# Kernel optimization log

Hardware: AMD Instinct MI355X
Metric: run time of the kernel (lower is better)

The kernel has to match this reference:

```python
import math
import jax
import jax.numpy as jnp
from jax import lax

D_MODEL = 1024
BATCH = 8
SEQ = 4096
DEPTH = 2

GRID_W = 64
CTX_LEN = 256
EPS = 1e-6
W_LRU = 256
LRU_BLOCKS = 4
LRU_BLK = W_LRU // LRU_BLOCKS
CONV_W = 4
LRU_C = 8.0
W_S5 = 256
S5_H = 16
S5_G = W_S5 // S5_H
S5_P = 64
DA_HEADS = 4
DA_DH = 64
DA_DV = 2 * DA_DH
W_DA = DA_HEADS * DA_DV
MIX_W = W_LRU + W_S5 + W_DA
SIDE_W = W_LRU + W_S5 + 2 * W_DA
IN_W = 2 * SIDE_W
SPLIT4 = (W_LRU, W_LRU + W_S5, W_LRU + W_S5 + W_DA)
Q_BLOCK = 128
ROPE_BASE = 10000.0
ROPE_F = DA_DH // 4


F32 = jnp.float32


def rms_norm(x, g):
    xf = x.astype(F32)
    y = xf * lax.rsqrt(jnp.mean(xf * xf, axis=-1, keepdims=True) + EPS)
    return (y * g.astype(F32)).astype(x.dtype)


def centred_dwconv(u, w, b):
    left = CONV_W // 2
    y = lax.conv_general_dilated(u, w.astype(u.dtype)[:, None, :], window_strides=(1,),
                                 padding=[(left, CONV_W - 1 - left)],
                                 dimension_numbers=('NWC', 'WIO', 'NWC'),
                                 feature_group_count=u.shape[-1])
    return y + b.astype(u.dtype)


def real_linear_op(e1, e2):
    a1, b1 = e1
    a2, b2 = e2
    return a1 * a2, a2 * b1 + b2


def complex_linear_op(e1, e2):
    ar1, ai1, br1, bi1 = e1
    ar2, ai2, br2, bi2 = e2
    return (ar1 * ar2 - ai1 * ai2, ar1 * ai2 + ai1 * ar2,
            ar2 * br1 - ai2 * bi1 + br2, ar2 * bi1 + ai2 * br1 + bi2)


def real_scan(a, b, h0, reverse):
    if h0 is not None:
        idx = a.shape[1] - 1 if reverse else 0
        b = b.at[:, idx].add(a[:, idx] * h0)
    _, h = lax.associative_scan(real_linear_op, (a, b), reverse=reverse, axis=1)
    return h


def block_diag(xb, w):
    y = jnp.einsum('btnc,ncd->btnd', xb, w.astype(F32))
    return y.reshape(xb.shape[0], xb.shape[1], -1)


def rglru_scans(u, conv_w, conv_b, wa, ba, wx, bx, lam, h0):
    bsz, t, _ = u.shape
    xc = centred_dwconv(u, conv_w, conv_b).astype(F32)
    xb = xc.reshape(bsz, t, LRU_BLOCKS, LRU_BLK)
    hs = []
    for d in range(2):
        gate_r = jax.nn.sigmoid(block_diag(xb, wa[d]) + ba[d].astype(F32))
        gate_i = jax.nn.sigmoid(block_diag(xb, wx[d]) + bx[d].astype(F32))
        log_a = -LRU_C * gate_r * jax.nn.softplus(-lam[d].astype(F32))
        a = jnp.exp(log_a)
        b = jnp.sqrt(-jnp.expm1(2.0 * log_a)) * (gate_i * xc)
        hs.append(real_scan(a, b, None if h0 is None else h0[d], reverse=(d == 1)))
    return hs


def s5_discretise(lam_re, lam_im, log_dt, b_re, b_im):
    lam_re = lam_re.astype(F32)
    lam_im = lam_im.astype(F32)
    dt = jnp.exp(log_dt.astype(F32))[:, None]
    mag = jnp.exp(lam_re * dt)
    ang = lam_im * dt
    ab_re = mag * jnp.cos(ang)
    ab_im = mag * jnp.sin(ang)
    nr = ab_re - 1.0
    ni = ab_im
    den = lam_re * lam_re + lam_im * lam_im
    cf_re = ((nr * lam_re + ni * lam_im) / den)[..., None]
    cf_im = ((ni * lam_re - nr * lam_im) / den)[..., None]
    b_re = b_re.astype(F32)
    b_im = b_im.astype(F32)
    return ab_re, ab_im, cf_re * b_re - cf_im * b_im, cf_re * b_im + cf_im * b_re


def s5_scan(u, disc, h0, reverse):
    ab_re, ab_im, bb_re, bb_im = disc
    bsz, t, _ = u.shape
    ug = u.astype(F32).reshape(bsz, t, S5_G, S5_H)
    bu_re = jnp.einsum('btgh,gph->btgp', ug, bb_re)
    bu_im = jnp.einsum('btgh,gph->btgp', ug, bb_im)
    if h0 is not None:
        idx = t - 1 if reverse else 0
        h_re, h_im = h0
        bu_re = bu_re.at[:, idx].add(ab_re * h_re - ab_im * h_im)
        bu_im = bu_im.at[:, idx].add(ab_re * h_im + ab_im * h_re)
    a_re = jnp.broadcast_to(ab_re, bu_re.shape)
    a_im = jnp.broadcast_to(ab_im, bu_im.shape)
    _, _, s_re, s_im = lax.associative_scan(complex_linear_op, (a_re, a_im, bu_re, bu_im),
                                            reverse=reverse, axis=1)
    return s_re, s_im


def final_state(states, reverse):
    idx = 0 if reverse else -1
    return states[0][:, idx], states[1][:, idx]


def s5_output(u, states, c_re, c_im, d_skip, w_glu, b_glu):
    uf = u.astype(F32)
    bsz, t, _ = u.shape
    y = d_skip.astype(F32) * uf
    for d in range(2):
        s_re, s_im = states[d]
        r = (jnp.einsum('btgp,ghp->btgh', s_re, c_re[d].astype(F32))
             - jnp.einsum('btgp,ghp->btgh', s_im, c_im[d].astype(F32)))
        y = y + r.reshape(bsz, t, W_S5)
    z = jax.nn.gelu(y)
    return z * jax.nn.sigmoid(z @ w_glu.astype(F32) + b_glu.astype(F32))


def rot_half(x, ang):
    f = ang.shape[-1]
    cos = jnp.cos(ang).astype(x.dtype)[:, None, None, :]
    sin = jnp.sin(ang).astype(x.dtype)[:, None, None, :]
    x1, x2 = x[..., :f], x[..., f:]
    return jnp.concatenate([x1 * cos - x2 * sin, x2 * cos + x1 * sin], axis=-1)


def rope_axial(x, ang_row, ang_col):
    half = x.shape[-1] // 2
    return jnp.concatenate([rot_half(x[..., :half], ang_row), rot_half(x[..., half:], ang_col)], axis=-1)


def diff_softmax_attend(q, k, v, lam):
    s = jnp.einsum('bqhmd,bkhmd->bhmqk', q, k).astype(F32) * (DA_DH ** -0.5)
    p = jax.nn.softmax(s, axis=-1)
    w = p[:, :, 0] - lam * p[:, :, 1]
    return jnp.einsum('bhqk,bkhe->bqhe', w.astype(v.dtype), v)


def latent_diff_attention(q, k_all, v_all, lam):
    bsz, t = q.shape[:2]
    nb = t // Q_BLOCK
    qb = jnp.moveaxis(q.reshape(bsz, nb, Q_BLOCK, DA_HEADS, 2, DA_DH), 1, 0)
    ob = lax.map(lambda qq: diff_softmax_attend(qq, k_all, v_all, lam), qb)
    return jnp.moveaxis(ob, 0, 1).reshape(bsz, t, DA_HEADS, DA_DV)


def combine_branches(h_lru, s5_st, u_s5, o_att, g_lru, g_s5, g_att,
                     c_re, c_im, d_skip, w_glu, b_glu, da_g, lam_init, w_out):
    dtype = g_lru.dtype
    bsz, t, _ = g_lru.shape
    y_a = (h_lru[0] + h_lru[1]) * jax.nn.silu(g_lru.astype(F32))
    y_s = s5_output(u_s5, s5_st, c_re, c_im, d_skip, w_glu, b_glu) * jax.nn.silu(g_s5.astype(F32))
    o = rms_norm(o_att, da_g).astype(F32) * (1.0 - lam_init)
    y_d = o.reshape(bsz, t, W_DA) * jax.nn.silu(g_att.astype(F32))
    y = jnp.concatenate([y_a.astype(dtype), y_s.astype(dtype), y_d.astype(dtype)], axis=-1)
    return y @ w_out


def setup_inputs(seed: int = 0) -> dict:
    key = jax.random.key(seed)
    ks = iter(jax.random.split(key, 32))
    L, D = DEPTH, D_MODEL

    def nrm(shape, scale):
        return scale * jax.random.normal(next(ks), shape, F32)

    x = nrm((BATCH, SEQ, D), 1.0)
    c = nrm((BATCH, D), 1.0)
    ctx = nrm((BATCH, CTX_LEN, D), 1.0)
    c_ctx = nrm((D,), 1.0)
    norm_g = 1.0 + nrm((L, D), 0.02)
    w_mod = nrm((L, D, 3 * D), 0.5 * D ** -0.5)
    b_mod = nrm((L, 3 * D), 0.02)
    w_in = nrm((L, D, IN_W), D ** -0.5)
    w_out = nrm((L, MIX_W, D), MIX_W ** -0.5)
    lru_conv_w = nrm((L, CONV_W, W_LRU), CONV_W ** -0.5)
    lru_conv_b = nrm((L, W_LRU), 0.02)
    lru_wa = nrm((L, 2, LRU_BLOCKS, LRU_BLK, LRU_BLK), LRU_BLK ** -0.5)
    lru_ba = nrm((L, 2, W_LRU), 0.02)
    lru_wx = nrm((L, 2, LRU_BLOCKS, LRU_BLK, LRU_BLK), LRU_BLK ** -0.5)
    lru_bx = nrm((L, 2, W_LRU), 0.02)
    a_pow = jax.random.uniform(next(ks), (L, 2, W_LRU), F32, 0.9, 0.999)
    a0 = a_pow ** (1.0 / LRU_C)
    lru_lam = jnp.log(a0) - jnp.log1p(-a0)
    s5_lam_re = -0.5 + nrm((L, 2, S5_G, S5_P), 0.01)
    s5_lam_im = jnp.pi * jnp.arange(S5_P, dtype=F32) + nrm((L, 2, S5_G, S5_P), 0.01)
    s5_log_dt = jax.random.uniform(next(ks), (L, 2, S5_G), F32, math.log(1e-3), math.log(1e-1))
    s5_b_re = nrm((L, 2, S5_G, S5_P, S5_H), (2 * S5_H) ** -0.5)
    s5_b_im = nrm((L, 2, S5_G, S5_P, S5_H), (2 * S5_H) ** -0.5)
    s5_c_re = nrm((L, 2, S5_G, S5_H, S5_P), 0.5)
    s5_c_im = nrm((L, 2, S5_G, S5_H, S5_P), 0.5)
    s5_d = nrm((L, W_S5), 1.0)
    s5_w_glu = nrm((L, W_S5, W_S5), W_S5 ** -0.5)
    s5_b_glu = nrm((L, W_S5), 0.02)
    da_lam = nrm((L, 2, 2, DA_DH), 0.1)
    da_norm_g = 1.0 + nrm((L, DA_DV), 0.02)
    final_g = 1.0 + nrm((D,), 0.02)
    return {'x': x, 'c': c, 'ctx': ctx, 'c_ctx': c_ctx, 'norm_g': norm_g,
            'w_mod': w_mod, 'b_mod': b_mod, 'w_in': w_in, 'w_out': w_out,
            'lru_conv_w': lru_conv_w, 'lru_conv_b': lru_conv_b, 'lru_wa': lru_wa, 'lru_ba': lru_ba,
            'lru_wx': lru_wx, 'lru_bx': lru_bx, 'lru_lam': lru_lam,
            's5_lam_re': s5_lam_re, 's5_lam_im': s5_lam_im, 's5_log_dt': s5_log_dt,
            's5_b_re': s5_b_re, 's5_b_im': s5_b_im, 's5_c_re': s5_c_re, 's5_c_im': s5_c_im,
            's5_d': s5_d, 's5_w_glu': s5_w_glu, 's5_b_glu': s5_b_glu,
            'da_lam': da_lam, 'da_norm_g': da_norm_g, 'final_g': final_g}


def reference(x, c, ctx, c_ctx, norm_g, w_mod, b_mod, w_in, w_out,
              lru_conv_w, lru_conv_b, lru_wa, lru_ba, lru_wx, lru_bx, lru_lam,
              s5_lam_re, s5_lam_im, s5_log_dt, s5_b_re, s5_b_im, s5_c_re, s5_c_im,
              s5_d, s5_w_glu, s5_b_glu, da_lam, da_norm_g, final_g):
    bsz, t, _ = x.shape
    tc = ctx.shape[1]
    rows = t // GRID_W
    row_pos = jnp.broadcast_to(jnp.arange(rows, dtype=F32)[:, None], (rows, GRID_W)).reshape(t)
    col_pos = jnp.broadcast_to(jnp.arange(GRID_W, dtype=F32)[None, :], (rows, GRID_W)).reshape(t)
    inv_freq = jnp.exp(-math.log(ROPE_BASE) * jnp.arange(ROPE_F, dtype=F32) / ROPE_F)
    ang_row = row_pos[:, None] * inv_freq[None, :]
    ang_col = col_pos[:, None] * inv_freq[None, :]

    silu_c = jax.nn.silu(c)
    silu_cc = jax.nn.silu(c_ctx)
    h = x
    hc = ctx
    for l in range(DEPTH):
        last = l == DEPTH - 1
        shift, scale, gate = jnp.split(silu_c @ w_mod[l] + b_mod[l], 3, axis=-1)
        shift_c, scale_c, gate_c = jnp.split(silu_cc @ w_mod[l] + b_mod[l], 3, axis=-1)
        n_lat = rms_norm(h, norm_g[l]) * (1.0 + scale[:, None]) + shift[:, None]
        n_ctx = rms_norm(hc, norm_g[l]) * (1.0 + scale_c) + shift_c
        p_lat = n_lat @ w_in[l]
        p_ctx = n_ctx @ (w_in[l][:, :SIDE_W] if last else w_in[l])
        ua_l, us_l, k_l, v_l = jnp.split(p_lat[..., :SIDE_W], SPLIT4, axis=-1)
        ga_l, gs_l, q_l, gd_l = jnp.split(p_lat[..., SIDE_W:], SPLIT4, axis=-1)
        ua_c, us_c, k_c, v_c = jnp.split(p_ctx[..., :SIDE_W], SPLIT4, axis=-1)
# ... rest of the reference not shown
```

## Files before the change

kernel.hip:

```cpp
#include <hip/hip_runtime.h>
#include <hip/hip_bf16.h>
#include <hip/hip_cooperative_groups.h>
#include <cstdio>
#include <cstdint>
namespace cg = cooperative_groups;

#ifndef MULTI
#define MULTI 0
#endif
#ifndef PROBE_DUP
#define PROBE_DUP 0
#endif

#define DI __device__ __forceinline__
typedef unsigned short u16;
using bf16x8 = __attribute__((ext_vector_type(8))) short;
using s16x4  = __attribute__((ext_vector_type(4))) short;
using f32x4  = __attribute__((ext_vector_type(4))) float;
using f32x16 = __attribute__((ext_vector_type(16))) float;
using u32x4  = __attribute__((ext_vector_type(4))) unsigned;

constexpr int NB = 8, TL = 4096, DM = 1024, TC = 256, SEQ = TC + TL, ROWS = NB * SEQ;
constexpr int INW = 3072;
constexpr int C_UA = 0, C_US = 256, C_K = 512, C_V = 1024, C_GA = 1536, C_GS = 1792, C_Q = 2048, C_GD = 2560;
constexpr int NTHR = 512;
constexpr int LDS_BYTES = 131072;
constexpr float EPS = 1e-6f;

struct Params {
  const float *x, *c, *ctx, *c_ctx, *norm_g, *w_mod, *b_mod, *w_in, *w_out, *conv_w, *conv_b, *lru_wa, *lru_ba, *lru_wx, *lru_bx, *lru_lam,
      *s5_lam_re, *s5_lam_im, *s5_log_dt, *s5_b_re, *s5_b_im, *s5_c_re, *s5_c_im, *s5_d, *s5_w_glu, *s5_b_glu, *da_lam, *da_norm_g, *final_g;
  float* out;
  u16 *nbuf, *pbuf, *hl, *ys, *obuf, *winT, *woutT, *wgluT, *bbT, *cc, *lruWT;
  float *hc, *mod, *sa, *rope, *lamv;
  int* counters;
};

DI float bf2f(u16 u) { return __uint_as_float(((unsigned)u) << 16); }
DI u16 f2bf(float x) { unsigned u = __float_as_uint(x); u += 0x7fffu + ((u >> 16) & 1u); return (u16)(u >> 16); }
DI float sigmoid_f(float v) { return 1.f / (1.f + __expf(-v)); }
DI float silu_f(float v) { return v / (1.f + __expf(-v)); }
DI float gelu_tanh(float y) { float u = 0.7978845608028654f * (y + 0.044715f * y * y * y); float t = 1.f - 2.f / (__expf(2.f * u) + 1.f); return 0.5f * y * (1.f + t); }
DI int crow(int r, int hi) { return (r & 3) + 8 * (r >> 2) + 4 * hi; }
DI unsigned cvtpk(float lo, float hi) { unsigned r; asm volatile("v_cvt_pk_bf16_f32 %0, %1, %2" : "=v"(r) : "v"(lo), "v"(hi)); return r; }
DI float wave_sum(float v) { for (int o = 32; o > 0; o >>= 1) v += __shfl_xor(v, o); return v; }
DI int tid_opaque(int wid_s) { int t; asm volatile("v_mbcnt_lo_u32_b32 %0, -1, 0\n\tv_mbcnt_hi_u32_b32 %0, -1, %0" : "=v"(t)); return (wid_s << 6) + t; }
#define MFMA32(a, b, c) __builtin_amdgcn_mfma_f32_32x32x16_bf16((a), (b), (c), 0, 0, 0)

DI void transpose_job(const int tix, const float* __restrict__ src, u16* __restrict__ dst, int K, int N, int kt, int nt, float* lds) {
  const int tid = tix, c = tid & 63, r0 = tid >> 6;
  for (int i = 0; i < 8; ++i) { int r = r0 + 8 * i; lds[r * 65 + c] = src[(size_t)(kt * 64 + r) * N + nt * 64 + c]; }
  __syncthreads();
  for (int i = 0; i < 8; ++i) { int r = r0 + 8 * i; dst[(size_t)(nt * 64 + r) * K + kt * 64 + c] = f2bf(lds[c * 65 + r]); }
  __syncthreads();
}

DI void mod_job(const int tix, const Params& p, int job, float* lds) {
  const int tid = tix;
  const int l = job / 96, cb = (job % 96) * 32;
  for (int i = tid; i < 9 * 1024; i += NTHR) { float v = i < 8192 ? p.c[i] : p.c_ctx[i - 8192]; lds[i] = silu_f(v); }
  __syncthreads();
  const int col = tid & 31, kg = tid >> 5;
  float acc[9];
#pragma unroll
  for (int r = 0; r < 9; ++r) acc[r] = 0.f;
  for (int k = kg * 64; k < kg * 64 + 64; ++k) {
    float w = p.w_mod[((size_t)l * 1024 + k) * 3072 + cb + col];
#pragma unroll
    for (int r = 0; r < 9; ++r) acc[r] += lds[r * 1024 + k] * w;
  }
  float* red = lds + 9 * 1024;
#pragma unroll
  for (int r = 0; r < 9; ++r) red[(kg * 9 + r) * 32 + col] = acc[r];
  __syncthreads();
  if (tid < 288) {
    int r = tid >> 5, c2 = tid & 31; float s = p.b_mod[l * 3072 + cb + c2];
    for (int g = 0; g < 16; ++g) s += red[(g * 9 + r) * 32 + c2];
    p.mod[(l * 9 + r) * 3072 + cb + c2] = s;
  }
  __syncthreads();
}

DI void phase_prep(const int tix, const Params& p, char* smem) {
  float* lds = (float*)smem;
  constexpr int J_WIN = 2 * 16 * 48, J_WOUT = 2 * 16 * 16, J_GLU = 2 * 4 * 4, J_LRU = 32, J_MOD = 192;
  constexpr int JT = J_WIN + J_WOUT + J_GLU + J_LRU + J_MOD;
  for (int job = blockIdx.x; job < JT; job += gridDim.x) {
    int j = job;
    if (j < J_WIN) { int l = j / 768, r = j % 768; transpose_job(tix, p.w_in + (size_t)l * 1024 * 3072, p.winT + (size_t)l * 3072 * 1024, 1024, 3072, r / 48, r % 48, lds); continue; }
    j -= J_WIN;
    if (j < J_WOUT) { int l = j / 256, r = j % 256; transpose_job(tix, p.w_out + (size_t)l * 1024 * 1024, p.woutT + (size_t)l * 1024 * 1024, 1024, 1024, r / 16, r % 16, lds); continue; }
    j -= J_WOUT;
    if (j < J_GLU) { int l = j / 16, r = j % 16; transpose_job(tix, p.s5_w_glu + (size_t)l * 65536, p.wgluT + (size_t)l * 65536, 256, 256, r / 4, r % 4, lds); continue; }
    j -= J_GLU;
    if (j < J_LRU) { int m = j >> 1, gate = j & 1;
      transpose_job(tix, (gate ? p.lru_wx : p.lru_wa) + (size_t)m * 4096, p.lruWT + (size_t)(m * 2 + gate) * 4096, 64, 64, 0, 0, lds); continue; }
    j -= J_LRU;
    mod_job(tix, p, j, lds);
  }
  const int gtid = blockIdx.x * NTHR + tix, gsz = gridDim.x * NTHR;
  constexpr int N_S5 = 4096, N_CC = 131072, N_ROPE = 1024;
  for (int i = gtid; i < N_S5 + N_CC + N_ROPE + 4; i += gsz) {
    if (i < N_S5) {
      const int idx = i, ldg = idx >> 6, pp = idx & 63;
      float lr = p.s5_lam_re[idx], li = p.s5_lam_im[idx], dt = expf(p.s5_log_dt[ldg]);
      float mag = expf(lr * dt), ang = li * dt, sn = sinf(ang), cs = cosf(ang);
      float abr = mag * cs, abi = mag * sn, nr = abr - 1.f, ni = abi, den = lr * lr + li * li;
      float cfr = (nr * lr + ni * li) / den, cfi = (ni * lr - nr * li) / den;
      p.sa[idx * 2] = abr; p.sa[idx * 2 + 1] = abi;
      for (int h = 0; h < 16; ++h) {
        float br = p.s5_b_re[idx * 16 + h], bi = p.s5_b_im[idx * 16 + h];
        p.bbT[((size_t)(ldg * 2 + 0) * 64 + pp) * 16 + h] = f2bf(cfr * br - cfi * bi);
        p.bbT[((size_t)(ldg * 2 + 1) * 64 + pp) * 16 + h] = f2bf(cfr * bi + cfi * br);
      }
    } else if (i < N_S5 + N_CC) {
      const int e = i - N_S5, k = e & 127, lc = e >> 7;
      float v = k < 64 ? p.s5_c_re[lc * 64 + k] : -p.s5_c_im[lc * 64 + (k - 64)];
      p.cc[e] = f2bf(v);
    } else if (i < N_S5 + N_CC + N_ROPE) {
      const int e = i - N_S5 - N_CC, pos = e >> 4, f = e & 15;
      float inv = expf(-9.210340371976184f * (float)f / 16.f), ang = (float)pos * inv;
      p.rope[e] = cosf(ang); p.rope[1024 + e] = sinf(ang);
    } else {
      const int e = i - N_S5 - N_CC - N_ROPE;
      if (e < 2) {
        const int l = e; const float* dl = p.da_lam + l * 256;
        float s0 = 0.f, s1 = 0.f;
        for (int k = 0; k < 64; ++k) { s0 += dl[k] * dl[64 + k]; s1 += dl[128 + k] * dl[192 + k]; }
        float lam_init = 0.8f - 0.6f * expf(-0.3f * (float)l);
        p.lamv[l] = expf(s0) - expf(s1) + lam_init; p.lamv[2 + l] = lam_init;
      } else { for (int k = 0; k < 8; ++k) p.counters[(e - 2) * 8 + k] = 0; }
    }
  }
}

DI void phase_norm(const int tix, const Params& p, int l) {
  const int wid = tix >> 6, lane = tix & 63;
  const float* g = p.norm_g + l * 1024;
  for (int row = blockIdx.x * 8 + wid; row < ROWS; row += gridDim.x * 8) {
    const int b = row / SEQ, s = row % SEQ;
    const float* src; int mrow;
    if (s < TC) { src = (l == 0 ? p.ctx : p.hc) + ((size_t)b * TC + s) * 1024; mrow = 8; }
    else { src = (l == 0 ? p.x : p.out) + ((size_t)b * TL + (s - TC)) * 1024; mrow = b; }
    const float* md = p.mod + (l * 9 + mrow) * 3072;
    f32x4 v[4]; float ss = 0.f;
#pragma unroll
    for (int i = 0; i < 4; ++i) { v[i] = *(const f32x4*)(src + i * 256 + lane * 4); ss += v[i][0] * v[i][0] + v[i][1] * v[i][1] + v[i][2] * v[i][2] + v[i][3] * v[i][3]; }
    ss = wave_sum(ss);
    const float r = rsqrtf(ss * (1.f / 1024.f) + EPS);
#pragma unroll
    for (int i = 0; i < 4; ++i) {
      const int c0 = i * 256 + lane * 4;
      f32x4 gg = *(const f32x4*)(g + c0), sh = *(const f32x4*)(md + c0), sc = *(const f32x4*)(md + 1024 + c0);
      float o0 = v[i][0] * r * gg[0] * (1.f + sc[0]) + sh[0], o1 = v[i][1] * r * gg[1] * (1.f + sc[1]) + sh[1];
      float o2 = v[i][2] * r * gg[2] * (1.f + sc[2]) + sh[2], o3 = v[i][3] * r * gg[3] * (1.f + sc[3]) + sh[3];
      uint2 w; w.x = cvtpk(o0, o1); w.y = cvtpk(o2, o3);
      *(uint2*)(p.nbuf + (size_t)row * 1024 + c0) = w;
    }
  }
}

namespace gm {
constexpr int BM = 256, BK = 64, HALF = 128, NXCD = 8, WGM = 8, HT = HALF * BK, KD = 1024;
DI int lds_byte(int r, int c) { int st = (r >> 4) * 2 + (c >> 5), rr = r & 15, cc = c & 31, ob = rr * 64 + cc * 2; return st * 1024 + (ob ^ (((ob >> 9) & 1) << 5)); }
DI void stage_rc(int b, int& R, int& C) { int st = b / 1024, sb = b % 1024, swz = sb ^ (((sb >> 9) & 1) << 5); R = (st >> 1) * 16 + swz / 64; C = (st & 1) * 32 + (swz % 64) / 2; }

template <int MODE>
DI void gemm_tile(const int tix, const Params& p, int l, const u16* __restrict__ A, const u16* __restrict__ Bt, int brow, int bcol, u16* shm) {
  constexpr int K = KD;
#define SA(b, h) (shm + ((b) * 2 + (h)) * HT)
#define SB(b, h) (shm + (4 + (b) * 2 + (h)) * HT)
#define STAGE(P, BASE, br, kt) do { const u16* _gp = (BASE) + ((long)(br) * K + (long)(kt) * BK); \
      __builtin_amdgcn_global_load_lds((const unsigned*)(_gp + voff0), (__attribute__((address_space(3))) unsigned*)((char*)(P) + wbase), 16, 0, 0); \
      __builtin_amdgcn_global_load_lds((const unsigned*)(_gp + voff1), (__attribute__((address_space(3))) unsigned*)((char*)(P) + wbase + 8192), 16, 0, 0); } while (0)
#define LDA(dst, b, h) for (int m = 0; m < 4; ++m) for (int k = 0; k < 2; ++k) \
    dst[m][k] = *reinterpret_cast<const bf16x8*>((char*)SA(b, h) + lds_byte(wr * 64 + m * 16 + fr, k * 32 + fq * 8))
#define LDB(dst, b, h) for (int n = 0; n < 2; ++n) for (int k = 0; k < 2; ++k) \
    dst[n][k] = *reinterpret_cast<const bf16x8*>((char*)SB(b, h) + lds_byte(wc * 32 + n * 16 + fr, k * 32 + fq * 8))
#define MMA(ai, bj, At, Bt_) do { __builtin_amdgcn_s_setprio(1); \
    for (int m = 0; m < 4; ++m) for (int n = 0; n < 2; ++n) for (int k = 0; k < 2; ++k) \
      acc[ai][bj][m][n] = __builtin_amdgcn_mfma_f32_16x16x32_bf16(Bt_[n][k], At[m][k], acc[ai][bj][m][n], 0, 0, 0); \
    __builtin_amdgcn_s_setprio(0); } while (0)
#define WAIT_V(n) asm volatile("s_waitcnt vmcnt(" #n ")" ::: "memory")
#define WAIT_L(n) asm volatile("s_waitcnt lgkmcnt(" #n ")" ::: "memory")
#define BAR __builtin_amdgcn_s_barrier()
#define SCHED __builtin_amdgcn_sched_barrier(0)
  const int wid = __builtin_amdgcn_readfirstlane(tix >> 6), lane = tix & 63, wr = wid >> 2, wc = wid & 3, fr = lane & 15, fq = lane >> 4;
  const int wbase = wid * 1024;
// ... 435 lines not shown
          const float vr = sre[st][i] + ar[st][j] * cr_ - ai[st][j] * ci_;
          const float vi = sim[st][i] + ar[st][j] * ci_ + ai[st][j] * cr_;
          const int m = crow(i, h);
          const unsigned w = cvtpk(vr, vi);
          Sl[m * 136 + st * 32 + r] = (u16)(w & 0xffffu);
          Sl[m * 136 + 64 + st * 32 + r] = (u16)(w >> 16);
        }
      }
    }
    WAVE_SYNC();
#pragma unroll
    for (int mt = 0; mt < 2; ++mt) {
      f32x4 y = {};
#pragma unroll
      for (int s = 0; s < 4; ++s) {
        const bf16x8 a = *reinterpret_cast<const bf16x8*>(Sl + (mt * 16 + c16) * 136 + 32 * s + 8 * kq);
        y = __builtin_amdgcn_mfma_f32_16x16x32_bf16(a, cf[s], y, 0, 0, 0);
      }
#pragma unroll
      for (int j = 0; j < 4; ++j) { const int s = smap(sg0 + mt * 16 + kq * 4 + j, dir); yout[(size_t)s * 256] = f2bf(y[j]); }
    }
    __syncthreads();
  }
}

DI void phase_mix(const int tix, const Params& p, int l, char* smem, int* s_item, int cbase = 0) {
  const int tid = tix, wid = __builtin_amdgcn_readfirstlane(tid >> 6);
#define NEXT_ITEM(cidx) if (tid == 0) *s_item = atomicAdd(&p.counters[l * 8 + cbase + (cidx)], 1); __syncthreads(); const int item = *s_item; __syncthreads();
  for (int rep = 0; rep < ((PROBE_DUP & 1) ? 2 : 1); ++rep)
  for (;;) { NEXT_ITEM(0 + 3 * rep); if (item >= 128) break; lru_wg_item(tix, p, l, item, smem); }
  for (int rep = 0; rep < ((PROBE_DUP & 2) ? 2 : 1); ++rep)
  for (;;) { NEXT_ITEM(1 + 3 * rep); if (item >= 256) break; s5_wg_item(tix, p, l, item, smem); }
  const int n_att = 1024 + (l == 0 ? 64 : 0);
  for (int rep = 0; rep < ((PROBE_DUP & 4) ? 2 : 1); ++rep)
  for (;;) {
    NEXT_ITEM(2 + 3 * rep); if (item >= n_att) break;
    int b, hm, q0, seq;
    if (item < 1024) { const int qb = item & 15; hm = (item >> 4) & 7; b = item >> 7; q0 = TC + qb * 256; seq = SEQ; }
    else { const int a = item - 1024; hm = a & 7; b = a >> 3; q0 = 0; seq = TC; }
    const u16* base = p.pbuf + (size_t)b * SEQ * INW;
    at::attn_body(tix, base + (size_t)q0 * INW + C_Q + hm * 64, base + C_K + hm * 64, base + C_V + (hm >> 1) * 128,
                  p.obuf + ((size_t)b * SEQ + q0) * 1024 + hm * 128, seq, smem);
  }
#undef NEXT_ITEM
}

DI void unpack8(const bf16x8 v, float* f) {
#pragma unroll
  for (int k = 0; k < 8; ++k) f[k] = bf2f((u16)v[k]);
}
DI bf16x8 pack8(const float* f) {
  u32x4 w = {cvtpk(f[0], f[1]), cvtpk(f[2], f[3]), cvtpk(f[4], f[5]), cvtpk(f[6], f[7])};
  return *reinterpret_cast<bf16x8*>(&w);
}
DI void phase_combine(const int tix, const Params& p, int l, char* smem) {
  const int tid = tix, wid = tid >> 6, lane = tid & 63, r = lane & 31, h = lane >> 5;
  float* zf = (float*)smem;
  u16* zb = (u16*)(smem + 32 * 260 * 4);
  const float lam = p.lamv[l], onem = 1.f - p.lamv[2 + l];
  bf16x8 wg[16];
  { const u16* wt = p.wgluT + (size_t)l * 65536 + (size_t)(wid * 32 + r) * 256 + 8 * h;
#pragma unroll
    for (int s = 0; s < 16; ++s) wg[s] = *reinterpret_cast<const bf16x8*>(wt + 16 * s); }
  const float bglu = p.s5_b_glu[l * 256 + wid * 32 + r];
  const size_t DSTRIDE = (size_t)ROWS * 256;
  for (int item = blockIdx.x; item < ROWS / 32; item += gridDim.x) {
    const int row0 = item * 32;
    if (l == 1 && (row0 % SEQ) < TC) continue;
#pragma unroll
    for (int i = 0; i < 2; ++i) {
      const int id = tid + NTHR * i, rr = id >> 5, c8 = (id & 31) * 8; const size_t row = row0 + rr;
      const u16* pr = p.pbuf + row * INW;
      float h0[8], h1[8], y0[8], y1[8], ga[8], us[8], o[8], z[8];
      unpack8(*reinterpret_cast<const bf16x8*>(p.hl + row * 256 + c8), h0);
      unpack8(*reinterpret_cast<const bf16x8*>(p.hl + DSTRIDE + row * 256 + c8), h1);
      unpack8(*reinterpret_cast<const bf16x8*>(p.ys + row * 256 + c8), y0);
      unpack8(*reinterpret_cast<const bf16x8*>(p.ys + DSTRIDE + row * 256 + c8), y1);
      unpack8(*reinterpret_cast<const bf16x8*>(pr + C_GA + c8), ga);
      unpack8(*reinterpret_cast<const bf16x8*>(pr + C_US + c8), us);
      const f32x4 d0 = *reinterpret_cast<const f32x4*>(p.s5_d + l * 256 + c8), d1 = *reinterpret_cast<const f32x4*>(p.s5_d + l * 256 + c8 + 4);
#pragma unroll
      for (int k = 0; k < 8; ++k) {
        o[k] = (h0[k] + h1[k]) * silu_f(ga[k]);
        z[k] = gelu_tanh((k < 4 ? d0[k] : d1[k - 4]) * us[k] + y0[k] + y1[k]);
      }
      *reinterpret_cast<bf16x8*>(p.nbuf + row * 1024 + c8) = pack8(o);
      *reinterpret_cast<f32x4*>(zf + rr * 260 + c8) = f32x4{z[0], z[1], z[2], z[3]};
      *reinterpret_cast<f32x4*>(zf + rr * 260 + c8 + 4) = f32x4{z[4], z[5], z[6], z[7]};
      *reinterpret_cast<bf16x8*>(zb + rr * 264 + c8) = pack8(z);
    }
    __syncthreads();
    f32x16 acc = {};
#pragma unroll
    for (int s = 0; s < 16; ++s) {
      const bf16x8 a = *reinterpret_cast<const bf16x8*>(zb + r * 264 + 16 * s + 8 * h);
      acc = MFMA32(a, wg[s], acc);
    }
#pragma unroll
    for (int i = 0; i < 16; ++i) {
      const int m = crow(i, h), col = wid * 32 + r;
      const float zz = zf[m * 260 + col];
      zf[m * 260 + col] = zz * sigmoid_f(acc[i] + bglu);
    }
    __syncthreads();
#pragma unroll
    for (int i = 0; i < 2; ++i) {
      const int id = tid + NTHR * i, rr = id >> 5, c8 = (id & 31) * 8; const size_t row = row0 + rr;
      float gs[8], o[8];
      unpack8(*reinterpret_cast<const bf16x8*>(p.pbuf + row * INW + C_GS + c8), gs);
      const f32x4 g0 = *reinterpret_cast<const f32x4*>(zf + rr * 260 + c8), g1 = *reinterpret_cast<const f32x4*>(zf + rr * 260 + c8 + 4);
#pragma unroll
      for (int k = 0; k < 8; ++k) o[k] = (k < 4 ? g0[k] : g1[k - 4]) * silu_f(gs[k]);
      *reinterpret_cast<bf16x8*>(p.nbuf + row * 1024 + 256 + c8) = pack8(o);
    }
#pragma unroll
    for (int it = 0; it < 4; ++it) {
      const int pair = (tid >> 4) + 32 * it, rr = pair >> 2, head = pair & 3, e8 = (tid & 15) * 8; const size_t row = row0 + rr;
      float o1[8], o2[8], gd[8], v[8], o[8];
      unpack8(*reinterpret_cast<const bf16x8*>(p.obuf + row * 1024 + head * 256 + e8), o1);
      unpack8(*reinterpret_cast<const bf16x8*>(p.obuf + row * 1024 + head * 256 + 128 + e8), o2);
      unpack8(*reinterpret_cast<const bf16x8*>(p.pbuf + row * INW + C_GD + head * 128 + e8), gd);
      const f32x4 n0 = *reinterpret_cast<const f32x4*>(p.da_norm_g + l * 128 + e8), n1 = *reinterpret_cast<const f32x4*>(p.da_norm_g + l * 128 + e8 + 4);
      float ss = 0.f;
#pragma unroll
      for (int k = 0; k < 8; ++k) { v[k] = o1[k] - lam * o2[k]; ss += v[k] * v[k]; }
      ss += __shfl_xor(ss, 1); ss += __shfl_xor(ss, 2); ss += __shfl_xor(ss, 4); ss += __shfl_xor(ss, 8);
      const float rinv = rsqrtf(ss * (1.f / 128.f) + EPS) * onem;
#pragma unroll
      for (int k = 0; k < 8; ++k) o[k] = v[k] * rinv * (k < 4 ? n0[k] : n1[k - 4]) * silu_f(gd[k]);
      *reinterpret_cast<bf16x8*>(p.nbuf + row * 1024 + 512 + head * 128 + e8) = pack8(o);
    }
    __syncthreads();
  }
}

DI void phase_final(const int tix, const Params& p) {
  const int wid = tix >> 6, lane = tix & 63;
  for (int row = blockIdx.x * 8 + wid; row < NB * TL; row += gridDim.x * 8) {
    float* src = p.out + (size_t)row * 1024;
    f32x4 v[4]; float ss = 0.f;
#pragma unroll
    for (int i = 0; i < 4; ++i) { v[i] = *(const f32x4*)(src + i * 256 + lane * 4); ss += v[i][0] * v[i][0] + v[i][1] * v[i][1] + v[i][2] * v[i][2] + v[i][3] * v[i][3]; }
    ss = wave_sum(ss);
    const float r = rsqrtf(ss * (1.f / 1024.f) + EPS);
#pragma unroll
    for (int i = 0; i < 4; ++i) {
      f32x4 gg = *(const f32x4*)(p.final_g + i * 256 + lane * 4);
      f32x4 o = {v[i][0] * r * gg[0], v[i][1] * r * gg[1], v[i][2] * r * gg[2], v[i][3] * r * gg[3]};
      *(f32x4*)(src + i * 256 + lane * 4) = o;
    }
  }
}

#if MULTI
template <int K> __global__ void __launch_bounds__(NTHR) phase_kernel(Params p, int ph) {
  extern __shared__ __attribute__((aligned(16))) char smem[];
  __shared__ int s_item;
  const int wid_s = __builtin_amdgcn_readfirstlane((int)__builtin_amdgcn_workitem_id_x() >> 6);
  const int l = (ph - 1) / 5;
  if (K == 0) phase_prep(tid_opaque(wid_s), p, smem);
  else if (K == 6) phase_final(tid_opaque(wid_s), p);
  else if (K == 1) phase_norm(tid_opaque(wid_s), p, l);
  else if (K == 2) gm::gemm_phase<0>(tid_opaque(wid_s), p, l, p.nbuf, p.winT + (size_t)l * 3072 * 1024, 12, smem);
  else if (K == 3) phase_mix(tid_opaque(wid_s), p, l, smem, &s_item);
  else if (K == 4) phase_combine(tid_opaque(wid_s), p, l, smem);
  else gm::gemm_phase<1>(tid_opaque(wid_s), p, l, p.nbuf, p.woutT + (size_t)l * 1024 * 1024, 4, smem);
}
template <int K> static void launch_phase(const Params& p, int ph, hipStream_t stream) {
  (void)hipFuncSetAttribute((const void*)phase_kernel<K>, hipFuncAttributeMaxDynamicSharedMemorySize, LDS_BYTES);
  hipLaunchKernelGGL(phase_kernel<K>, dim3(256), dim3(NTHR), LDS_BYTES, stream, p, ph);
}
#else
__global__ void __launch_bounds__(NTHR) mega_kernel(Params p) {
  extern __shared__ __attribute__((aligned(16))) char smem[];
  __shared__ int s_item;
  const int wid_s = __builtin_amdgcn_readfirstlane((int)__builtin_amdgcn_workitem_id_x() >> 6);
  cg::grid_group grid = cg::this_grid();
  for (int rep = 0; rep < ((PROBE_DUP & 64) ? 2 : 1); ++rep) { phase_prep(tid_opaque(wid_s), p, smem); grid.sync(); }
  for (int l = 0; l < 2; ++l) {
    for (int rep = 0; rep < ((PROBE_DUP & 8) ? 2 : 1); ++rep) { phase_norm(tid_opaque(wid_s), p, l); grid.sync(); }
    for (int rep = 0; rep < ((PROBE_DUP & 16) ? 2 : 1); ++rep) { gm::gemm_phase<0>(tid_opaque(wid_s), p, l, p.nbuf, p.winT + (size_t)l * 3072 * 1024, 12, smem); grid.sync(); }
    for (int rep = 0; rep < ((PROBE_DUP & 128) ? 2 : 1); ++rep) { phase_mix(tid_opaque(wid_s), p, l, smem, &s_item, rep * 3); grid.sync(); }
    for (int rep = 0; rep < ((PROBE_DUP & 32) ? 2 : 1); ++rep) { phase_combine(tid_opaque(wid_s), p, l, smem); grid.sync(); }
    for (int rep = 0; rep < (((PROBE_DUP & 256) && l == 0) ? 2 : 1); ++rep) { gm::gemm_phase<1>(tid_opaque(wid_s), p, l, p.nbuf, p.woutT + (size_t)l * 1024 * 1024, 4, smem); grid.sync(); }
  }
  phase_final(tid_opaque(wid_s), p);
}
#endif

extern "C" void kernel_launch(void* const* d_in, const int* in_sizes, int n_in, void* d_out, int out_size, void* d_ws, size_t ws_size, hipStream_t stream) {
  Params p{};
  const float** pf = (const float**)&p;
  for (int i = 0; i < 29; ++i) pf[i] = (const float*)d_in[i];
  p.out = (float*)d_out;
  char* w = (char*)d_ws; size_t off = 0;
  auto take = [&](size_t bytes) { char* r = w + off; off += (bytes + 255) & ~(size_t)255; return r; };
  p.nbuf = (u16*)take((size_t)ROWS * 1024 * 2);
  p.pbuf = (u16*)take((size_t)ROWS * INW * 2);
  p.hl = (u16*)take((size_t)2 * ROWS * 256 * 2);
  p.ys = (u16*)take((size_t)2 * ROWS * 256 * 2);
  p.obuf = (u16*)take((size_t)ROWS * 1024 * 2);
  p.winT = (u16*)take((size_t)2 * 3072 * 1024 * 2);
  p.woutT = (u16*)take((size_t)2 * 1024 * 1024 * 2);
  p.wgluT = (u16*)take((size_t)2 * 65536 * 2);
  p.bbT = (u16*)take((size_t)64 * 2 * 64 * 16 * 2);
  p.cc = (u16*)take((size_t)131072 * 2);
  p.lruWT = (u16*)take((size_t)32 * 4096 * 2);
  p.hc = (float*)take((size_t)NB * TC * 1024 * 4);
  p.mod = (float*)take((size_t)2 * 9 * 3072 * 4);
  p.sa = (float*)take((size_t)4096 * 2 * 4);
  p.rope = (float*)take((size_t)2048 * 4);
  p.lamv = (float*)take(256);
  p.counters = (int*)take(256);
  if (off > ws_size) { fprintf(stderr, "kernel_launch: workspace too small: need %zu have %zu\n", off, ws_size); return; }
#if MULTI
  launch_phase<0>(p, 0, stream);
  for (int l = 0; l < 2; ++l) {
    launch_phase<1>(p, 1 + 5 * l, stream); launch_phase<2>(p, 2 + 5 * l, stream); launch_phase<3>(p, 3 + 5 * l, stream);
    launch_phase<4>(p, 4 + 5 * l, stream); launch_phase<5>(p, 5 + 5 * l, stream);
  }
  launch_phase<6>(p, 11, stream);
#else
  static int grid_blocks = 0;
  if (!grid_blocks) {
    int dev = 0, cus = 0, per_cu = 0;
    hipGetDevice(&dev);
    hipDeviceGetAttribute(&cus, hipDeviceAttributeMultiprocessorCount, dev);
    hipFuncSetAttribute((const void*)mega_kernel, hipFuncAttributeMaxDynamicSharedMemorySize, LDS_BYTES);
    hipOccupancyMaxActiveBlocksPerMultiprocessor(&per_cu, (const void*)mega_kernel, NTHR, LDS_BYTES);
    if (per_cu < 1) per_cu = 1;
    grid_blocks = cus * per_cu;
  }
  void* args[] = {&p};
  hipError_t e = hipLaunchCooperativeKernel((const void*)mega_kernel, dim3(grid_blocks), dim3(NTHR), args, LDS_BYTES, stream);
  if (e != hipSuccess) fprintf(stderr, "cooperative launch failed: %s (grid %d)\n", hipGetErrorString(e), grid_blocks);
#endif
}
```

Measured before the change: 2.799 ms.

## Replace cooperative grid.sync with hierarchical per-XCD atomic barrier

Adds a two-level grid barrier: blocks first arrive on a per-XCD counter, read from the hardware XCC id, and the last arriver of each XCD then joins a top-level counter. This replaces cg grid.sync between the phases of the persistent megakernel. The aim is to cut cross-die atomic contention and barrier latency on the multi-XCD MI355X. It adds a memset launch per call, spin loops with a timeout escape, and a risk of memory-ordering mistakes.

```diff
diff --git a/kernel.hip b/kernel.hip
--- a/kernel.hip
+++ b/kernel.hip
@@ -34,6 +34,7 @@
   u16 *nbuf, *pbuf, *hl, *ys, *obuf, *winT, *woutT, *wgluT, *bbT, *cc, *lruWT;
   float *hc, *mod, *sa, *rope, *lamv;
   int* counters;
+  unsigned* xbar;
 };
 
 DI float bf2f(u16 u) { return __uint_as_float(((unsigned)u) << 16); }
@@ -775,6 +776,69 @@
   }
 }
 
+
+#define XB_TMO      128
+#define XB_XCNT(j)  (256  + 64 * (j))
+#define XB_XSUB(j)  (1280 + 64 * (j))
+#define XB_XGEN(j)  (2304 + 64 * (j))
+#define XB_TOP      3328
+#define XB_TOPGEN   3392
+#define XCD_BAR_WORDS 3456
+#define XB_SPIN_CAP (1u << 18)
+#define LAS __attribute__((address_space(3)))
+DI unsigned xb_ld(unsigned* p)              { return __hip_atomic_load(p, __ATOMIC_RELAXED, __HIP_MEMORY_SCOPE_AGENT); }
+DI unsigned xb_add(unsigned* p, unsigned v) { return __hip_atomic_fetch_add(p, v, __ATOMIC_RELAXED, __HIP_MEMORY_SCOPE_AGENT); }
+DI unsigned xb_xcc_id() { return (unsigned)__builtin_amdgcn_s_getreg((3 << 11) | 20) & 0xFu; }
+#define XB_SPIN(cond, bar) do { unsigned _sp = 0; while (cond) { __builtin_amdgcn_s_sleep(1); \
+    if ((++_sp & 255u) == 0u) { if (xb_ld(&(bar)[XB_TMO])) break; if (_sp > XB_SPIN_CAP) { atomicAdd(&(bar)[XB_TMO], 1u); break; } } } } while (0)
+struct XcdBarrier { unsigned* bar; unsigned x; volatile LAS unsigned* st; };
+DI XcdBarrier xcd_barrier_post(int tid, unsigned* bar, volatile LAS unsigned* st) {
+  XcdBarrier b; b.bar = bar; b.x = xb_xcc_id(); b.st = st;
+  if (tid == 0) (void)xb_add(&bar[XB_XCNT(b.x)], 1u);
+  return b;
+}
+DI void xcd_barrier_complete(unsigned* bar, unsigned x, unsigned& nloc, unsigned& nx) {
+  const unsigned G = gridDim.x;
+  unsigned sum, cnt, mine, sp = 0u;
+  for (;;) {
+    sum = 0u; cnt = 0u; mine = 0u;
+#pragma unroll
+    for (unsigned j = 0; j < 16; ++j) { const unsigned c = xb_ld(&bar[XB_XCNT(j)]); sum += c; cnt += (c > 0u) ? 1u : 0u; mine = (j == x) ? c : mine; }
+    if (sum == G) break;
+    __builtin_amdgcn_s_sleep(1);
+    if ((++sp & 255u) == 0u) { if (xb_ld(&bar[XB_TMO])) break; if (sp > XB_SPIN_CAP) { atomicAdd(&bar[XB_TMO], 1u); break; } }
+  }
+  nloc = mine > 0u ? mine : 1u; nx = cnt > 0u ? cnt : 1u;
+}
+DI void xcd_barrier(int tid, const XcdBarrier& b) {
+  asm volatile("s_waitcnt vmcnt(0)" ::: "memory");
+  __syncthreads();
+  if (tid == 0) {
+    unsigned* bar = b.bar;
+    __builtin_amdgcn_s_waitcnt(0);
+    unsigned nloc = b.st[0], nx = b.st[1];
+    if (nloc == 0u) { xcd_barrier_complete(bar, b.x, nloc, nx); b.st[0] = nloc; b.st[1] = nx; }
+    const unsigned old = xb_add(&bar[XB_XSUB(b.x)], 1u);
+    const unsigned gen = old / nloc;
+    if (old + 1u == (gen + 1u) * nloc) {
+      __builtin_amdgcn_fence(__ATOMIC_RELEASE, "agent");
+      asm volatile("s_waitcnt vmcnt(0)" ::: "memory");
+      const unsigned og = xb_add(&bar[XB_TOP], 1u);
+      const unsigned tg = og / nx;
+      if (og + 1u == (tg + 1u) * nx) xb_add(&bar[XB_TOPGEN], 1u);
+      else XB_SPIN(xb_ld(&bar[XB_TOPGEN]) == tg, bar);
+      __builtin_amdgcn_fence(__ATOMIC_ACQUIRE, "agent");
+      xb_add(&bar[XB_XGEN(b.x)], 1u);
+      asm volatile("s_waitcnt vmcnt(0)" ::: "memory");
+    } else {
+      XB_SPIN(xb_ld(&bar[XB_XGEN(b.x)]) == gen, bar);
+      __builtin_amdgcn_fence(__ATOMIC_ACQUIRE, "agent");
+      asm volatile("s_waitcnt vmcnt(0)" ::: "memory");
+    }
+  }
+  __syncthreads();
+}
+
 #if MULTI
 template <int K> __global__ void __launch_bounds__(NTHR) phase_kernel(Params p, int ph) {
   extern __shared__ __attribute__((aligned(16))) char smem[];
@@ -796,18 +860,24 @@
 #else
 __global__ void __launch_bounds__(NTHR) mega_kernel(Params p) {
   extern __shared__ __attribute__((aligned(16))) char smem[];
-  __shared__ int s_item;
+  __shared__ uint4 sh_words;
+  int* s_item = (int*)&sh_words;
   const int wid_s = __builtin_amdgcn_readfirstlane((int)__builtin_amdgcn_workitem_id_x() >> 6);
   cg::grid_group grid = cg::this_grid();
+  if (tid_opaque(wid_s) == 0) sh_words = make_uint4(0u, 0u, 0u, 0u);
+  __syncthreads();
+  XcdBarrier xb = xcd_barrier_post(tid_opaque(wid_s), p.xbar, (volatile LAS unsigned*)((unsigned*)&sh_words + 2));
+#define GSYNC() xcd_barrier(tid_opaque(wid_s), xb)
   for (int rep = 0; rep < ((PROBE_DUP & 64) ? 2 : 1); ++rep) { phase_prep(tid_opaque(wid_s), p, smem); grid.sync(); }
   for (int l = 0; l < 2; ++l) {
-    for (int rep = 0; rep < ((PROBE_DUP & 8) ? 2 : 1); ++rep) { phase_norm(tid_opaque(wid_s), p, l); grid.sync(); }
-    for (int rep = 0; rep < ((PROBE_DUP & 16) ? 2 : 1); ++rep) { gm::gemm_phase<0>(tid_opaque(wid_s), p, l, p.nbuf, p.winT + (size_t)l * 3072 * 1024, 12, smem); grid.sync(); }
-    for (int rep = 0; rep < ((PROBE_DUP & 128) ? 2 : 1); ++rep) { phase_mix(tid_opaque(wid_s), p, l, smem, &s_item, rep * 3); grid.sync(); }
-    for (int rep = 0; rep < ((PROBE_DUP & 32) ? 2 : 1); ++rep) { phase_combine(tid_opaque(wid_s), p, l, smem); grid.sync(); }
-    for (int rep = 0; rep < (((PROBE_DUP & 256) && l == 0) ? 2 : 1); ++rep) { gm::gemm_phase<1>(tid_opaque(wid_s), p, l, p.nbuf, p.woutT + (size_t)l * 1024 * 1024, 4, smem); grid.sync(); }
+    for (int rep = 0; rep < ((PROBE_DUP & 8) ? 2 : 1); ++rep) { phase_norm(tid_opaque(wid_s), p, l); GSYNC(); }
+    for (int rep = 0; rep < ((PROBE_DUP & 16) ? 2 : 1); ++rep) { gm::gemm_phase<0>(tid_opaque(wid_s), p, l, p.nbuf, p.winT + (size_t)l * 3072 * 1024, 12, smem); GSYNC(); }
+    for (int rep = 0; rep < ((PROBE_DUP & 128) ? 2 : 1); ++rep) { phase_mix(tid_opaque(wid_s), p, l, smem, s_item, rep * 3); GSYNC(); }
+    for (int rep = 0; rep < ((PROBE_DUP & 32) ? 2 : 1); ++rep) { phase_combine(tid_opaque(wid_s), p, l, smem); GSYNC(); }
+    for (int rep = 0; rep < (((PROBE_DUP & 256) && l == 0) ? 2 : 1); ++rep) { gm::gemm_phase<1>(tid_opaque(wid_s), p, l, p.nbuf, p.woutT + (size_t)l * 1024 * 1024, 4, smem); GSYNC(); }
   }
   phase_final(tid_opaque(wid_s), p);
+#undef GSYNC
 }
 #endif
 
@@ -835,6 +905,7 @@
   p.rope = (float*)take((size_t)2048 * 4);
   p.lamv = (float*)take(256);
   p.counters = (int*)take(256);
+  p.xbar = (unsigned*)take((size_t)XCD_BAR_WORDS * 4);
   if (off > ws_size) { fprintf(stderr, "kernel_launch: workspace too small: need %zu have %zu\n", off, ws_size); return; }
 #if MULTI
   launch_phase<0>(p, 0, stream);
@@ -854,6 +925,7 @@
     if (per_cu < 1) per_cu = 1;
     grid_blocks = cus * per_cu;
   }
+  (void)hipMemsetAsync(p.xbar, 0, (size_t)XCD_BAR_WORDS * 4, stream);
   void* args[] = {&p};
   hipError_t e = hipLaunchCooperativeKernel((const void*)mega_kernel, dim3(grid_blocks), dim3(NTHR), args, LDS_BYTES, stream);
   if (e != hipSuccess) fprintf(stderr, "cooperative launch failed: %s (grid %d)\n", hipGetErrorString(e), grid_blocks);
```

Result: faster. 2.566 ms (-8.3%).
